# Optimization experiments

Measured on AMD Instinct MI355X. Metric: run time of the kernel, lower is better.

Reference implementation:

```python
import math
import jax, jax.numpy as jnp
from jax import lax
import numpy as np

D_MODEL = 1024
BATCH = 4
SEQ = 4096
DEPTH = 2

PLE_DIM = 256
HEAD_DIM = 64
ROPE_THETA = 10000.0
Q_BLOCK = 128
NEG = -1e30
BIG = 1e30
EPS = 1e-6
H_A = 8
W_A = H_A * HEAD_DIM
FORGET_BIAS_MEAN = 4.0
H_B = 8
G_B = 2
W_B = H_B * HEAD_DIM
KV_B = G_B * HEAD_DIM
L_CMP = 32
CMP_STRIDE = 16
CMP_HIDDEN = 256
L_SEL = 64
TOP_N = 16
SEL_Q_BLOCK = 64
WINDOW = 512
H_C = 4
DH_C = HEAD_DIM
W_C = H_C * 2 * DH_C
N_BRANCH = 3
SPLIT_SIZES = (W_A, W_A, W_A, H_A, W_A,
               W_B, KV_B, KV_B, KV_B, KV_B, KV_B, KV_B, 3 * H_B, W_B,
               2 * H_C * DH_C, 2 * H_C * DH_C, W_C, W_C,
               N_BRANCH * D_MODEL)
N_IN = sum(SPLIT_SIZES)


def rmsnorm(x, g):
    xf = x.astype(jnp.float32)
    y = xf * lax.rsqrt(jnp.mean(xf * xf, axis=-1, keepdims=True) + EPS)
    return (y * g.astype(jnp.float32)).astype(x.dtype)


def rope(t, positions):
    half = t.shape[-1] // 2
    inv_freq = ROPE_THETA ** (-jnp.arange(half, dtype=jnp.float32) / half)
    ang = positions.astype(jnp.float32)[:, :, None, None] * inv_freq
    cos, sin = jnp.cos(ang), jnp.sin(ang)
    tf = t.astype(jnp.float32)
    t1, t2 = tf[..., :half], tf[..., half:]
    return jnp.concatenate([t1 * cos - t2 * sin, t2 * cos + t1 * sin], axis=-1).astype(t.dtype)


def split_cols(proj):
    points = np.cumsum(np.array(SPLIT_SIZES))[:-1].tolist()
    return jnp.split(proj, points, axis=-1)


def forgetting_attention(q, k, v, logf):
    B, S, H, Dh = q.shape
    nb = S // Q_BLOCK
    scale = Dh ** -0.5
    c = jnp.cumsum(logf, axis=1)
    c_keys = c.transpose(0, 2, 1)
    q_blocks = q.reshape(B, nb, Q_BLOCK, H, Dh).transpose(1, 0, 2, 3, 4)
    c_blocks = c.reshape(B, nb, Q_BLOCK, H).transpose(1, 0, 3, 2)
    kpos = jnp.arange(S)

    def block(args):
        n, qi, ci = args
        s = jnp.einsum('bqhd,bkhd->bhqk', qi, k, preferred_element_type=jnp.float32) * scale
        s = s + ci[..., None] - c_keys[:, :, None, :]
        qpos = n * Q_BLOCK + jnp.arange(Q_BLOCK)
        mask = kpos[None, :] <= qpos[:, None]
        prob = jax.nn.softmax(jnp.where(mask, s, NEG), axis=-1)
        return jnp.einsum('bhqk,bkhd->bqhd', prob.astype(v.dtype), v)

    out = lax.map(block, (jnp.arange(nb), q_blocks, c_blocks))
    return out.transpose(1, 0, 2, 3, 4).reshape(B, S, H, Dh)


def compress_blocks(t, pe, w1, b1, w2):
    B, S, G, Dh = t.shape
    n_c = (S - L_CMP) // CMP_STRIDE + 1
    idx = jnp.arange(n_c)[:, None] * CMP_STRIDE + jnp.arange(L_CMP)[None, :]
    blocks = t[:, idx] + pe[None, None, :, None, :]
    flat = blocks.transpose(0, 1, 3, 2, 4).reshape(B, n_c, G, L_CMP * Dh)
    hid = jax.nn.silu(flat @ w1 + b1)
    return hid @ w2


def nsa_attention(q, q_rot, k_cmp, v_cmp, k_sel, v_sel, k_win, v_win, gates):
    B, S, H, Dh = q.shape
    G = k_sel.shape[2]
    hpg = H // G
    scale = Dh ** -0.5
    n_c = k_cmp.shape[1]
    n_sel = S // L_SEL
    top_n = min(TOP_N, n_sel)
    t = jnp.arange(S)

    qg = q.reshape(B, S, G, hpg, Dh)
    s_c = jnp.einsum('bsghd,bcgd->bghsc', qg, k_cmp, preferred_element_type=jnp.float32) * scale
    c_end = jnp.arange(n_c) * CMP_STRIDE + L_CMP - 1
    mask_c = c_end[None, :] <= t[:, None]
    p_c = jax.nn.softmax(jnp.where(mask_c, s_c, NEG), axis=-1) * mask_c
    o_cmp = jnp.einsum('bghsc,bcgd->bsghd', p_c.astype(v_cmp.dtype), v_cmp).reshape(B, S, H, Dh)

    c_start = jnp.arange(n_c) * CMP_STRIDE
    j_start = jnp.arange(n_sel) * L_SEL
    cover = ((c_start[:, None] < j_start[None, :] + L_SEL)
             & (c_start[:, None] + L_CMP > j_start[None, :])).astype(jnp.float32)
    imp = jnp.einsum('bghsc,cj->bgsj', p_c, cover)
    jj = jnp.arange(n_sel)[None, :]
    tb = (t // L_SEL)[:, None]
    valid = jj <= tb
    forced = (jj == 0) | (jj == tb) | (jj == tb - 1)
    score = jnp.where(forced, BIG, jnp.where(valid, imp, -BIG))
    _, sel_idx = lax.top_k(score, top_n)

    ks_blk = k_sel.reshape(B, n_sel, L_SEL, G, Dh).transpose(0, 3, 1, 2, 4)
    vs_blk = v_sel.reshape(B, n_sel, L_SEL, G, Dh).transpose(0, 3, 1, 2, 4)
    nqb = S // SEL_Q_BLOCK
    q_sb = q_rot.reshape(B, nqb, SEL_Q_BLOCK, G, hpg, Dh).transpose(1, 0, 3, 2, 4, 5)
    idx_sb = sel_idx.reshape(B, G, nqb, SEL_Q_BLOCK, top_n).transpose(2, 0, 1, 3, 4)
    bi = jnp.arange(B)[:, None, None, None]
    gi = jnp.arange(G)[None, :, None, None]

    def sel_block(args):
        n, qi, ii = args
        kg = ks_blk[bi, gi, ii]
        vg = vs_blk[bi, gi, ii]
        s = jnp.einsum('bgqhd,bgqnld->bghqnl', qi, kg, preferred_element_type=jnp.float32) * scale
        kpos = ii[..., None] * L_SEL + jnp.arange(L_SEL)
        qpos = n * SEL_Q_BLOCK + jnp.arange(SEL_Q_BLOCK)
        mask = kpos <= qpos[None, None, :, None, None]
        s = jnp.where(mask[:, :, None], s, NEG).reshape(B, G, hpg, SEL_Q_BLOCK, top_n * L_SEL)
        prob = jax.nn.softmax(s, axis=-1).reshape(B, G, hpg, SEL_Q_BLOCK, top_n, L_SEL)
        return jnp.einsum('bghqnl,bgqnld->bqghd', prob.astype(vg.dtype), vg)

    o_sel = lax.map(sel_block, (jnp.arange(nqb), q_sb, idx_sb))
    o_sel = o_sel.transpose(1, 0, 2, 3, 4, 5).reshape(B, S, H, Dh)

    kw_pad = jnp.pad(k_win, ((0, 0), (WINDOW, 0), (0, 0), (0, 0)))
    vw_pad = jnp.pad(v_win, ((0, 0), (WINDOW, 0), (0, 0), (0, 0)))
    nwb = S // Q_BLOCK
    q_wb = q_rot.reshape(B, nwb, Q_BLOCK, G, hpg, Dh).transpose(1, 0, 2, 3, 4, 5)
    ii_ = jnp.arange(Q_BLOCK)[:, None]
    jw = jnp.arange(Q_BLOCK + WINDOW)[None, :]
    band = (jw > ii_) & (jw <= ii_ + WINDOW)

    def win_block(args):
        n, qi = args
        kk = lax.dynamic_slice_in_dim(kw_pad, n * Q_BLOCK, Q_BLOCK + WINDOW, axis=1)
        vv = lax.dynamic_slice_in_dim(vw_pad, n * Q_BLOCK, Q_BLOCK + WINDOW, axis=1)
        s = jnp.einsum('bqghd,bkgd->bghqk', qi, kk, preferred_element_type=jnp.float32) * scale
        mask = band & (n * Q_BLOCK + jw - WINDOW >= 0)
        prob = jax.nn.softmax(jnp.where(mask, s, NEG), axis=-1)
        return jnp.einsum('bghqk,bkgd->bqghd', prob.astype(vv.dtype), vv)

    o_win = lax.map(win_block, (jnp.arange(nwb), q_wb))
    o_win = o_win.transpose(1, 0, 2, 3, 4, 5).reshape(B, S, H, Dh)

    return gates[..., 0:1] * o_cmp + gates[..., 1:2] * o_sel + gates[..., 2:3] * o_win


def differential_attention(q, k, v, lam, lam_init, subln_g):
    B, S, H, _, Dh = q.shape
    nb = S // Q_BLOCK
    scale = Dh ** -0.5
    q_blocks = q.reshape(B, nb, Q_BLOCK, H, 2, Dh).transpose(1, 0, 2, 3, 4, 5)
    kpos = jnp.arange(S)

    def block(args):
        n, qi = args
        s = jnp.einsum('bqhmd,bkhmd->bhmqk', qi, k, preferred_element_type=jnp.float32) * scale
        qpos = n * Q_BLOCK + jnp.arange(Q_BLOCK)
        mask = kpos[None, :] <= qpos[:, None]
        prob = jax.nn.softmax(jnp.where(mask, s, NEG), axis=-1)
        w = prob[:, :, 0] - lam * prob[:, :, 1]
        return jnp.einsum('bhqk,bkhe->bqhe', w.astype(v.dtype), v)

    out = lax.map(block, (jnp.arange(nb), q_blocks))
    out = out.transpose(1, 0, 2, 3, 4).reshape(B, S, H, 2 * Dh)
    return rmsnorm(out, subln_g) * (1.0 - lam_init)


def setup_inputs(seed: int = 0) -> dict:
    key = jax.random.key(seed)
    ks = jax.random.split(key, 24)
    f32 = jnp.float32

    def nrm(k, shape, scale):
        return jax.random.normal(k, shape, f32) * scale

    x = nrm(ks[0], (BATCH, SEQ, D_MODEL), 1.0)
    p = nrm(ks[1], (DEPTH, BATCH, SEQ, PLE_DIM), 1.0)
    offset = jax.random.randint(ks[2], (BATCH, 1), 0, 1024, dtype=jnp.int32)
    positions = offset + jnp.arange(SEQ, dtype=jnp.int32)[None, :]
    return {
        'x': x,
        'p': p,
        'positions': positions,
        'norm_g': 1.0 + nrm(ks[3], (DEPTH, D_MODEL), 0.02),
        'w_in': nrm(ks[4], (DEPTH, D_MODEL, N_IN), D_MODEL ** -0.5),
        'b_forget': FORGET_BIAS_MEAN + nrm(ks[5], (DEPTH, H_A), 0.5),
        'cmp_pe_k': nrm(ks[6], (DEPTH, L_CMP, HEAD_DIM), 0.1),
        'cmp_w1_k': nrm(ks[7], (DEPTH, L_CMP * HEAD_DIM, CMP_HIDDEN), (L_CMP * HEAD_DIM) ** -0.5),
        'cmp_b1_k': nrm(ks[8], (DEPTH, CMP_HIDDEN), 0.01),
        'cmp_w2_k': nrm(ks[9], (DEPTH, CMP_HIDDEN, HEAD_DIM), CMP_HIDDEN ** -0.5),
        'cmp_pe_v': nrm(ks[10], (DEPTH, L_CMP, HEAD_DIM), 0.1),
        'cmp_w1_v': nrm(ks[11], (DEPTH, L_CMP * HEAD_DIM, CMP_HIDDEN), (L_CMP * HEAD_DIM) ** -0.5),
        'cmp_b1_v': nrm(ks[12], (DEPTH, CMP_HIDDEN), 0.01),
        'cmp_w2_v': nrm(ks[13], (DEPTH, CMP_HIDDEN, HEAD_DIM), CMP_HIDDEN ** -0.5),
        'diff_lam': nrm(ks[14], (DEPTH, 4, DH_C), 0.1),
        'diff_subln_g': 1.0 + nrm(ks[15], (DEPTH, 2 * DH_C), 0.02),
        'w_br_a': nrm(ks[16], (DEPTH, W_A, D_MODEL), W_A ** -0.5),
        'w_br_b': nrm(ks[17], (DEPTH, W_B, D_MODEL), W_B ** -0.5),
        'w_br_c': nrm(ks[18], (DEPTH, W_C, D_MODEL), W_C ** -0.5),
        'w_out': nrm(ks[19], (DEPTH, D_MODEL, D_MODEL), D_MODEL ** -0.5),
        'w_ple': nrm(ks[20], (DEPTH, PLE_DIM, D_MODEL), PLE_DIM ** -0.5),
        'w_ple_gate': nrm(ks[21], (DEPTH, D_MODEL, D_MODEL), D_MODEL ** -0.5),
        'final_g': 1.0 + nrm(ks[22], (D_MODEL,), 0.02),
    }


def reference(x, p, positions, norm_g, w_in, b_forget, cmp_pe_k, cmp_w1_k, cmp_b1_k, cmp_w2_k,
              cmp_pe_v, cmp_w1_v, cmp_b1_v, cmp_w2_v, diff_lam, diff_subln_g,
              w_br_a, w_br_b, w_br_c, w_out, w_ple, w_ple_gate, final_g):
    B, S, D = x.shape
    for i in range(DEPTH):
        h = rmsnorm(x, norm_g[i])
        proj = jnp.einsum('bsd,dn->bsn', h, w_in[i])
        (qa, ka, va, fa, za,
         qb, kcb, vcb, ksb, vsb, kwb, vwb, gb, zb,
         qc, kc, vc, zc, mg) = split_cols(proj)

        logf = jax.nn.log_sigmoid(fa.astype(jnp.float32) + b_forget[i].astype(jnp.float32))
        ya = forgetting_attention(qa.reshape(B, S, H_A, HEAD_DIM), ka.reshape(B, S, H_A, HEAD_DIM),
                                  va.reshape(B, S, H_A, HEAD_DIM), logf)
        ya = ya.reshape(B, S, W_A) * jax.nn.silu(za)

# ... rest of the reference not shown
```

## Files before the change

### kernel.hip

```cpp
#include <hip/hip_runtime.h>
#include <hip/hip_cooperative_groups.h>
#include <cstdio>
#include <cstdint>

typedef unsigned short bf16;
typedef short bf16x8 __attribute__((ext_vector_type(8)));
typedef float f32x4 __attribute__((ext_vector_type(4)));
typedef float f32x16 __attribute__((ext_vector_type(16)));
typedef unsigned u32x4 __attribute__((ext_vector_type(4)));
typedef unsigned u32x2 __attribute__((ext_vector_type(2)));

constexpr int BATCH = 4, SEQ = 4096, DM = 1024, M = BATCH * SEQ, DEPTH = 2, NIN = 8992, NP = 6144;
constexpr float EPS = 1e-6f;
constexpr float LOG2E = 1.4426950408889634f;
constexpr float C2 = 0.125f * LOG2E;
constexpr size_t MiB = 1u << 20;
constexpr size_t OFF_CTL = 0;
constexpr size_t OFF_WIN = 1 * MiB, OFF_WMG = 13 * MiB, OFF_WBR = 19 * MiB, OFF_CW1 = 22 * MiB, OFF_CW2 = 24 * MiB, OFF_CB1 = 24 * MiB + 128 * 1024;
constexpr size_t OFF_WOUT = 25 * MiB, OFF_WPG = 29 * MiB, OFF_WPL = 33 * MiB;
constexpr size_t OFF_XB = 34 * MiB, OFF_ZA = 66 * MiB, OFF_ZB = 82 * MiB, OFF_ZC = 98 * MiB;
constexpr size_t OFF_COS = 114 * MiB, OFF_SIN = 116 * MiB, OFF_PB = 118 * MiB;
constexpr size_t OFF_LOGF = 134 * MiB, OFF_CF = 134 * MiB + 512 * 1024, OFF_GATES = 135 * MiB, OFF_SSP = 136 * MiB + 512 * 1024;
constexpr size_t OFF_KCMP = 136 * MiB + 768 * 1024, OFF_VCMP = 137 * MiB, OFF_SELM = 137 * MiB + 256 * 1024;
constexpr size_t OFF_QA = 139 * MiB, OFF_KA = 155 * MiB, OFF_VA = 171 * MiB, OFF_QB = 187 * MiB, OFF_QC = 203 * MiB, OFF_KC = 219 * MiB, OFF_VC = 235 * MiB;
// ... 614 lines not shown
    if constexpr (NDB == 4) { v_issue<2>(vf, vaddr); LGKM_WAIT0(); pv2(st.o[2], st.o[3], vf, pf); }
    return moved;
}
__device__ __forceinline__ void pv_only2(f32x16 (&o)[2], unsigned vaddr, const f32x16& p0, const f32x16& p1) {
    VFr vf; v_issue<0>(vf, vaddr); bf16x8 pf[4]; pack_p(pf, p0, p1); LGKM_WAIT0(); pv2(o[0], o[1], vf, pf);
}

__device__ __forceinline__ void fox_unit(unsigned char* lds, unsigned char* ws, int bh, int qb, unsigned* qc, int dry = 0) {
    int tid_o = threadIdx.x; asm volatile("" : "+v"(tid_o));
    const int tid = tid_o, lane = tid & 63, wid = __builtin_amdgcn_readfirstlane(tid >> 6), r32 = lane & 31, hi = lane >> 5;
    const unsigned lds0 = (unsigned)(uintptr_t)lds;
    const lds_cptr L = (lds_cptr)lds;
    const int qrow = 256 * qb + 32 * wid + r32, wrow0 = 256 * qb + 32 * wid;
    const int NTl = 4 * (qb + 1);
    const char* Kg = (const char*)(ws + OFF_KA) + (size_t)bh * 524288 + wid * 1024 + lane * 16;
    const char* Vg = (const char*)(ws + OFF_VA) + (size_t)bh * 524288 + wid * 1024 + lane * 16;
    const char* Cg = (const char*)(ws + OFF_CF) + (size_t)bh * 16384 + lane * 4;
    const unsigned kdst = (unsigned)__builtin_amdgcn_readfirstlane(lds0 + A_KRING + wid * 1024), vdst = (unsigned)__builtin_amdgcn_readfirstlane(lds0 + A_VRING + wid * 1024),
                   cdst = (unsigned)__builtin_amdgcn_readfirstlane(lds0 + A_CFRING + wid * 256);
#define FOX_DMA(t, slot) do { glds16(Kg + (size_t)(t) * 8192, kdst + (slot) * A_SLOT); glds16(Vg + (size_t)(t) * 8192, vdst + (slot) * A_SLOT); glds4(Cg + (size_t)(t) * 256, cdst + (slot) * 2048); } while (0)
    asm volatile("s_waitcnt vmcnt(0)" ::: "memory");
    FOX_DMA(0, 0); FOX_DMA(1, 1);
    bf16x8 qf[4];
    { const bf16* Q = (const bf16*)(ws + OFF_QA) + ((size_t)bh * 4096 + qrow) * 64 + 8 * hi;
#pragma unroll
      for (int d0 = 0; d0 < 4; ++d0) qf[d0] = *(const bf16x8*)(Q + 16 * d0); }
    FlashSt<2> st; flash_init3<2>(st);
    const int vb = lane_vbase(lane);
    const unsigned kaddr0 = lds0 + A_KRING + hi * 1024 + r32 * 16, vaddr0 = lds0 + A_VRING + vb;
    Q_TAKE(qn, qc);
    asm volatile("" : "+v"(qf[0]), "+v"(qf[1]), "+v"(qf[2]), "+v"(qf[3]), "+v"(qn));
    asm volatile("s_waitcnt vmcnt(0)" ::: "memory");
    asm volatile("s_barrier" ::: "memory");
    Q_PARK(qn);
    int slot = 0;
    for (int t = 0; t < NTl; ++t) {
        const int s2 = (slot >= 1) ? slot - 1 : 2;
        if (t + 2 < NTl) FOX_DMA(t + 2, s2);
        if (64 * t <= wrow0 + 31 && dry != 4) {
            f32x16 p0, p1;
            { const unsigned ca = lds0 + A_CFRING + slot * 2048 + wid * 256 + 16 * hi; f32x4 c0, c1, c2, c3, c4, c5, c6, c7;
              DSR128(c0, ca, 0); DSR128(c1, ca, 32); DSR128(c2, ca, 64); DSR128(c3, ca, 96); DSR128(c4, ca, 128); DSR128(c5, ca, 160); DSR128(c6, ca, 192); DSR128(c7, ca, 224);
              LGKM_WAIT0();
              p0 = __builtin_shufflevector(__builtin_shufflevector(c0, c1, 0, 1, 2, 3, 4, 5, 6, 7), __builtin_shufflevector(c2, c3, 0, 1, 2, 3, 4, 5, 6, 7), 0, 1, 2, 3, 4, 5, 6, 7, 8, 9, 10, 11, 12, 13, 14, 15);
              p1 = __builtin_shufflevector(__builtin_shufflevector(c4, c5, 0, 1, 2, 3, 4, 5, 6, 7), __builtin_shufflevector(c6, c7, 0, 1, 2, 3, 4, 5, 6, 7), 0, 1, 2, 3, 4, 5, 6, 7, 8, 9, 10, 11, 12, 13, 14, 15);
              p0 = p0 - st.m; p1 = p1 - st.m; }
            qk_tile2(p0, p1, kaddr0 + slot * A_SLOT, qf);
            if (64 * t + 63 > wrow0) {
                const int kb = 64 * t + 4 * hi;
#pragma unroll
                for (int r = 0; r < 16; ++r) { const int kv = kb + (r & 3) + 8 * (r >> 2); if (kv > qrow) p0[r] = -INFINITY; if (kv + 32 > qrow) p1[r] = -INFINITY; }
            }
            if (dry != 3) (void)flash_update3<2>(st, p0, p1, vaddr0 + slot * A_SLOT); else { st.o[0] += p0; st.o[1] += p1; }
        }
        if (dry == 2) { asm volatile("s_waitcnt lgkmcnt(0)\n\ts_barrier" ::: "memory"); } else if (t + 2 < NTl) { A_WAIT_BAR(3); } else { A_WAIT_BAR(0); }
        slot = (slot == 2) ? 0 : slot + 1;
    }
#undef FOX_DMA
    const float lt = st.l + __shfl_xor(st.l, 32), il = 1.f / lt;
    const int b = bh >> 3, h = bh & 7;
    bf16* Y = (bf16*)(ws + OFF_ZA) + (size_t)(b * 4096 + qrow) * 512 + h * 64;
    bf16* Yd = dry ? (bf16*)(ws + OFF_SELM) + (tid * 64) : Y;
#pragma unroll
    for (int db = 0; db < 2; ++db)
#pragma unroll
        for (int rq = 0; rq < 4; ++rq) { bf16* yp = Y + 32 * db + 8 * rq + 4 * hi; bf16* yo = Yd + 32 * db + 8 * rq + 4 * hi; const u32x2 z = *(const u32x2*)yp;
            const float z0 = __uint_as_float(z.x << 16), z1 = __uint_as_float(z.x & 0xffff0000u), z2 = __uint_as_float(z.y << 16), z3 = __uint_as_float(z.y & 0xffff0000u);
            u32x2 o; o.x = pk2(st.o[db][4 * rq] * il * z0, st.o[db][4 * rq + 1] * il * z1); o.y = pk2(st.o[db][4 * rq + 2] * il * z2, st.o[db][4 * rq + 3] * il * z3);
            *(u32x2*)yo = o; }
}

__device__ __forceinline__ void diff_unit(unsigned char* lds, unsigned char* ws, int bhc, int qb, const float* subg, float lam, float lam_init, unsigned* qc, bool dry = false) {
    int tid_o = threadIdx.x; asm volatile("" : "+v"(tid_o));
    const int tid = tid_o, lane = tid & 63, wid = __builtin_amdgcn_readfirstlane(tid >> 6), r32 = lane & 31, hi = lane >> 5;
    const int map = wid >> 2, wl = wid & 3;
    const unsigned lds0 = (unsigned)(uintptr_t)lds;
    const lds_cptr L = (lds_cptr)lds;
    const int b = bhc >> 2, hc = bhc & 3;
    const int qrow = 128 * qb + 32 * wl + r32, wrow0 = 128 * qb + 32 * wl;
    const int NTl = 2 * (qb + 1);
    const char* Kg = (const char*)(ws + OFF_KC) + (size_t)(b * 8 + hc * 2) * 524288 + wid * 1024 + lane * 16;
    const char* Vg = (const char*)(ws + OFF_VC) + (size_t)bhc * 1048576 + wid * 1024 + lane * 16;
    const unsigned kdst = (unsigned)__builtin_amdgcn_readfirstlane(lds0 + A_KRING + wid * 1024), vdst = (unsigned)__builtin_amdgcn_readfirstlane(lds0 + A_VRING + wid * 1024);
#define DIFF_DMA(t, slot) do { glds16(Kg + (size_t)(t) * 8192, kdst + (slot) * A_SLOT); glds16(Kg + 524288 + (size_t)(t) * 8192, kdst + (slot) * A_SLOT + 8192); \
        glds16(Vg + (size_t)(t) * 16384, vdst + (slot) * A_SLOT); glds16(Vg + (size_t)(t) * 16384 + 8192, vdst + (slot) * A_SLOT + 8192); } while (0)
    asm volatile("s_waitcnt vmcnt(0)" ::: "memory");
    DIFF_DMA(0, 0); DIFF_DMA(1, 1);
    bf16x8 qf[4];
    { const bf16* Q = (const bf16*)(ws + OFF_QC) + ((size_t)(b * 8 + hc * 2 + map) * 4096 + qrow) * 64 + 8 * hi;
#pragma unroll
      for (int d0 = 0; d0 < 4; ++d0) qf[d0] = *(const bf16x8*)(Q + 16 * d0); }
    FlashSt<4> st; flash_init3<4>(st);
    f32x16 negm;
#pragma unroll
    for (int r = 0; r < 16; ++r) negm[r] = 0.f;
    const int vb = lane_vbase(lane);
    const unsigned kaddr0 = lds0 + A_KRING + map * 8192 + hi * 1024 + r32 * 16, vaddr0 = lds0 + A_VRING + vb;
    Q_TAKE(qn, qc);
    asm volatile("" : "+v"(qf[0]), "+v"(qf[1]), "+v"(qf[2]), "+v"(qf[3]), "+v"(qn));
    asm volatile("s_waitcnt vmcnt(0)" ::: "memory");
    asm volatile("s_barrier" ::: "memory");
    Q_PARK(qn);
    int slot = 0;
    for (int t = 0; t < NTl; ++t) {
        const int s2 = (slot >= 1) ? slot - 1 : 2;
        if (t + 2 < NTl) DIFF_DMA(t + 2, s2);
        if (64 * t <= wrow0 + 31) {
            f32x16 p0 = negm, p1 = negm;
            qk_tile2(p0, p1, kaddr0 + slot * A_SLOT, qf);
            if (64 * t + 63 > wrow0) {
                const int kb = 64 * t + 4 * hi;
#pragma unroll
                for (int r = 0; r < 16; ++r) { const int kv = kb + (r & 3) + 8 * (r >> 2); if (kv > qrow) p0[r] = -INFINITY; if (kv + 32 > qrow) p1[r] = -INFINITY; }
            }
            if (flash_update3<4>(st, p0, p1, vaddr0 + slot * A_SLOT)) {
#pragma unroll
                for (int r = 0; r < 16; ++r) negm[r] = -st.m; }
        }
        if (t + 2 < NTl) { A_WAIT_BAR(4); } else { A_WAIT_BAR(0); }
        slot = (slot == 2) ? 0 : slot + 1;
    }
#undef DIFF_DMA
    const float lt = st.l + __shfl_xor(st.l, 32), il = 1.f / lt;
    LAS float* stage = (LAS float*)lds + wl * 4096 + r32;
    if (map == 1) {
#pragma unroll
        for (int db = 0; db < 4; ++db)
#pragma unroll
            for (int r = 0; r < 16; ++r) stage[(32 * db + crow(r, hi)) * 32] = st.o[db][r] * il;
    }
    asm volatile("s_waitcnt lgkmcnt(0)\n\ts_barrier" ::: "memory");
    if (map == 0) {
        float ss = 0.f;
#pragma unroll
        for (int db = 0; db < 4; ++db)
#pragma unroll
            for (int r = 0; r < 16; ++r) { const float v = st.o[db][r] * il - lam * stage[(32 * db + crow(r, hi)) * 32]; st.o[db][r] = v; ss += v * v; }
        ss += __shfl_xor(ss, 32);
        const float rs = rsqrtf(ss * (1.f / 128.f) + EPS) * (1.f - lam_init);
        bf16* Y = (bf16*)(ws + OFF_ZC) + (size_t)(b * 4096 + qrow) * 512 + hc * 128;
        bf16* Yd = dry ? (bf16*)(ws + OFF_SELM) + (tid * 128) : Y;
#pragma unroll
        for (int db = 0; db < 4; ++db)
#pragma unroll
            for (int rq = 0; rq < 4; ++rq) { const int d = 32 * db + 8 * rq + 4 * hi; bf16* yp = Y + d; bf16* yo = Yd + d; const u32x2 z = *(const u32x2*)yp; const f32x4 g = *(const f32x4*)(subg + d);
                const float z0 = __uint_as_float(z.x << 16), z1 = __uint_as_float(z.x & 0xffff0000u), z2 = __uint_as_float(z.y << 16), z3 = __uint_as_float(z.y & 0xffff0000u);
                u32x2 o; o.x = pk2(st.o[db][4 * rq] * rs * g[0] * z0, st.o[db][4 * rq + 1] * rs * g[1] * z1); o.y = pk2(st.o[db][4 * rq + 2] * rs * g[2] * z2, st.o[db][4 * rq + 3] * rs * g[3] * z3);
                *(u32x2*)yo = o; }
    }
    asm volatile("s_waitcnt lgkmcnt(0)\n\ts_barrier" ::: "memory");
}

constexpr int N_SELM = 131072 + 256, N_UMASK = N_SELM + 512, N_SEQC = N_UMASK + 16, N_SEQD = N_SEQC + 80, N_CNT = N_SEQD + 16;
template <int MODE> __device__ __forceinline__ void nsa_ring(FlashSt<2>& st, unsigned char* lds, const char* Kg, const char* Vg, unsigned kdst, unsigned vdst, int n, int seqoff,
                                                             const bf16x8 (&qf)[4], int tb, int qloc, unsigned selLo, unsigned selHi, int r32, int hi, int vb) {
    const lds_cptr L = (lds_cptr)lds;
    const LAS unsigned char* seq = (const LAS unsigned char*)(L + seqoff);
    const unsigned lds0r = (unsigned)(uintptr_t)lds;
#define NSA_DMA(j, slot) do { glds16(Kg + (size_t)(j) * 8192, kdst + (slot) * A_SLOT); glds16(Vg + (size_t)(j) * 8192, vdst + (slot) * A_SLOT); } while (0)
    asm volatile("s_waitcnt vmcnt(0)" ::: "memory");
    { const int j0 = __builtin_amdgcn_readfirstlane((int)seq[0]); NSA_DMA(j0, 0); if (n > 1) { const int j1 = __builtin_amdgcn_readfirstlane((int)seq[1]); NSA_DMA(j1, 1); } }
    A_WAIT_BAR(0);
    int slot = 0;
    f32x16 negm;
#pragma unroll
    for (int r = 0; r < 16; ++r) negm[r] = 0.f;
    for (int i = 0; i < n; ++i) {
        const int s2 = (slot >= 1) ? slot - 1 : 2;
        if (i + 2 < n) { const int j2 = __builtin_amdgcn_readfirstlane((int)seq[i + 2]); NSA_DMA(j2, s2); }
        const int j = __builtin_amdgcn_readfirstlane((int)seq[i]);
        f32x16 p0 = negm, p1 = negm;
        qk_tile2(p0, p1, lds0r + A_KRING + hi * 1024 + r32 * 16 + slot * A_SLOT, qf);
        if (j == tb) {
#pragma unroll
            for (int r = 0; r < 16; ++r) { const int kv = 4 * hi + (r & 3) + 8 * (r >> 2); if (kv > qloc) p0[r] = -INFINITY; if (kv + 32 > qloc) p1[r] = -INFINITY; }
        } else if (MODE == 0) {
            const bool sel = (((j < 32) ? (selLo >> j) : (selHi >> (j - 32))) & 1u) != 0u;
            if (!sel) {
#pragma unroll
                for (int r = 0; r < 16; ++r) { p0[r] = -INFINITY; p1[r] = -INFINITY; } }
        } else if (j == tb - 8) {
#pragma unroll
            for (int r = 0; r < 16; ++r) { const int kv = 4 * hi + (r & 3) + 8 * (r >> 2); if (kv <= qloc) p0[r] = -INFINITY; if (kv + 32 <= qloc) p1[r] = -INFINITY; }
        }
        if (flash_update3<2>(st, p0, p1, lds0r + A_VRING + vb + slot * A_SLOT)) {
#pragma unroll
            for (int r = 0; r < 16; ++r) negm[r] = -st.m; }
        if (i + 2 < n) { A_WAIT_BAR(2); } else { A_WAIT_BAR(0); }
        slot = (slot == 2) ? 0 : slot + 1;
    }
#undef NSA_DMA
}
__device__ __forceinline__ void nsa_unit(unsigned char* lds, unsigned char* ws, int bg, int tb, unsigned* qc, bool dry = false) {
    int tid_o = threadIdx.x; asm volatile("" : "+v"(tid_o));
    const int tid = tid_o, lane = tid & 63, wid = __builtin_amdgcn_readfirstlane(tid >> 6), r32 = lane & 31, hi = lane >> 5;
    const unsigned lds0 = (unsigned)(uintptr_t)lds;
    const lds_cptr L = (lds_cptr)lds;
    const int b = bg >> 1, g = bg & 1, h = 4 * g + (wid >> 1), qloc = 32 * (wid & 1) + r32, t = 64 * tb + qloc, row = b * 4096 + t;
    const unsigned kdst = (unsigned)__builtin_amdgcn_readfirstlane(lds0 + A_KRING + wid * 1024), vdst = (unsigned)__builtin_amdgcn_readfirstlane(lds0 + A_VRING + wid * 1024);
    const int vb = lane_vbase(lane);
    LAS float* imp0 = (LAS float*)(L + 32768);
    LAS float* imp1 = (LAS float*)(L + 81920);
    LAS unsigned* selm = (LAS unsigned*)(L + N_SELM);
    LAS unsigned* umask = (LAS unsigned*)(L + N_UMASK);
    const int nvmax = 4 * tb + 3, nct = (nvmax + 63) >> 6;
    asm volatile("s_waitcnt vmcnt(0)" ::: "memory");
    { const char* Kc = (const char*)(ws + OFF_KCMP) + (size_t)bg * 32768 + wid * 1024 + lane * 16; const char* Vc = (const char*)(ws + OFF_VCMP) + (size_t)bg * 32768 + wid * 1024 + lane * 16;
      for (int ct = 0; ct < nct; ++ct) { glds16(Kc + ct * 8192, kdst + ct * 8192); glds16(Vc + ct * 8192, vdst + ct * 8192); } }
    bf16x8 qf[4];
    const bf16* Qp = (const bf16*)(ws + OFF_QB) + ((size_t)(b * 8 + h) * 4096 + t) * 64 + 8 * hi;
#pragma unroll
    for (int d0 = 0; d0 < 4; ++d0) qf[d0] = *(const bf16x8*)(Qp + 16 * d0);
    const float* gt = (const float*)(ws + OFF_GATES) + (size_t)row * 24 + (h & 7) * 3;
    float g0 = gt[0], g1 = gt[1], g2 = gt[2];
    Q_TAKE(qn, qc);
    asm volatile("" : "+v"(qf[0]), "+v"(qf[1]), "+v"(qf[2]), "+v"(qf[3]), "+v"(g0), "+v"(g1), "+v"(g2), "+v"(qn));
    A_WAIT_BAR(0);
    Q_PARK(qn);
    const int nv = (t >= 31) ? ((t - 31) >> 4) + 1 : 0;
    f32x16 y[2];
    {
        float m = -1e30f, l = 0.f;
        for (int ct = 0; ct < nct; ++ct) {
            f32x16 p0, p1;
#pragma unroll
            for (int r = 0; r < 16; ++r) { p0[r] = 0.f; p1[r] = 0.f; }
            qk_tile2(p0, p1, lds0 + A_KRING + hi * 1024 + r32 * 16 + ct * 8192, qf);
            const int cb = 64 * ct + 4 * hi;
#pragma unroll
            for (int r = 0; r < 16; ++r) { const int c = cb + (r & 3) + 8 * (r >> 2); if (c >= nv) p0[r] = -INFINITY; if (c + 32 >= nv) p1[r] = -INFINITY; }
            const float rm = rowmax32(p0, p1), mn = fmaxf(m, rm);
            float ls = 0.f;
#pragma unroll
            for (int r = 0; r < 16; ++r) ls += __builtin_amdgcn_exp2f(p0[r] - mn) + __builtin_amdgcn_exp2f(p1[r] - mn);
            l = l * __builtin_amdgcn_exp2f(m - mn) + ls; m = mn;
        }
        const float lt = l + __shfl_xor(l, 32), il = lt > 0.f ? 1.f / lt : 0.f;
        f32x16 oc[2];
#pragma unroll
        for (int r = 0; r < 16; ++r) { oc[0][r] = 0.f; oc[1][r] = 0.f; }
        float carry = 0.f;
        LAS float* ih = ((wid >> 1) == 0 ? imp0 : imp1 + ((wid >> 1) - 1) * 4096) + qloc * 64;
        const int isw = qloc ^ (hi << 5);
        for (int ct = 0; ct < nct; ++ct) {
            f32x16 p0, p1;
#pragma unroll
            for (int r = 0; r < 16; ++r) { p0[r] = 0.f; p1[r] = 0.f; }
            qk_tile2(p0, p1, lds0 + A_KRING + hi * 1024 + r32 * 16 + ct * 8192, qf);
            const int cb = 64 * ct + 4 * hi;
#pragma unroll
            for (int r = 0; r < 16; ++r) { const int c = cb + (r & 3) + 8 * (r >> 2);
                p0[r] = (c >= nv) ? 0.f : __builtin_amdgcn_exp2f(p0[r] - m) * il; p1[r] = (c + 32 >= nv) ? 0.f : __builtin_amdgcn_exp2f(p1[r] - m) * il; }
            {
                float qs[8], px[8];
#pragma unroll
                for (int k = 0; k < 4; ++k) { qs[k] = (p0[4 * k] + p0[4 * k + 1]) + (p0[4 * k + 2] + p0[4 * k + 3]); qs[4 + k] = (p1[4 * k] + p1[4 * k + 1]) + (p1[4 * k + 2] + p1[4 * k + 3]);
                    px[k] = __shfl_xor(p0[4 * k + 3], 32); px[4 + k] = __shfl_xor(p1[4 * k + 3], 32); }
#pragma unroll
                for (int k = 0; k < 8; ++k) { const float prev = k ? px[k - 1] : carry; ih[(16 * ct + 2 * k + hi) ^ isw] = qs[k] + (hi ? px[k] : prev); }
                carry = px[7];
            }
            pv_only2(oc, lds0 + A_VRING + vb + ct * 8192, p0, p1);
        }
#pragma unroll
        for (int r = 0; r < 16; ++r) { y[0][r] = g0 * oc[0][r]; y[1][r] = g0 * oc[1][r]; }
    }
    asm volatile("s_waitcnt lgkmcnt(0)\n\ts_barrier" ::: "memory");
    {
        const int q = lane, part = wid, j0 = 8 * part;
        LAS float* s0 = imp0 + q * 64;
        float sc[8];
#pragma unroll
        for (int i = 0; i < 8; ++i) { const int j = j0 + i; const bool forced = (j == 0) || (j == tb) || (j == tb - 1);
            const int c = (j ^ ((j & 1) << 5)) ^ q;
            const float sm = (s0[c] + imp1[q * 64 + c]) + (imp1[4096 + q * 64 + c] + imp1[8192 + q * 64 + c]);
            sc[i] = forced ? 1e30f : (j <= tb ? sm : -1e30f); }
#pragma unroll
        for (int i = 0; i < 8; ++i) { const int j = j0 + i; s0[(j ^ ((j & 1) << 5)) ^ q] = sc[i]; }
        asm volatile("s_waitcnt lgkmcnt(0)\n\ts_barrier" ::: "memory");
        int rank[8];
#pragma unroll
        for (int i = 0; i < 8; ++i) rank[i] = 0;
        const int kend = tb + 1, e1 = j0 < kend ? j0 : kend, e2 = j0 + 8 < kend ? j0 + 8 : kend;
#pragma unroll 4
        for (int k = 0; k < e1; ++k) { const float sk = s0[(k ^ ((k & 1) << 5)) ^ q];
#pragma unroll
            for (int i = 0; i < 8; ++i) rank[i] += (sk >= sc[i]) ? 1 : 0; }
        for (int k = e1; k < e2; ++k) { const float sk = s0[(k ^ ((k & 1) << 5)) ^ q];
#pragma unroll
            for (int i = 0; i < 8; ++i) rank[i] += (sk > sc[i] || (sk == sc[i] && k < j0 + i)) ? 1 : 0; }
#pragma unroll 4
        for (int k = e2; k < kend; ++k) { const float sk = s0[(k ^ ((k & 1) << 5)) ^ q];
#pragma unroll
            for (int i = 0; i < 8; ++i) rank[i] += (sk > sc[i]) ? 1 : 0; }
        unsigned bits = 0u, ub = 0u;
#pragma unroll
        for (int i = 0; i < 8; ++i) { const bool in = rank[i] < 16; bits |= in ? (1u << i) : 0u; ub |= (__builtin_amdgcn_ballot_w64(in) != 0ull) ? (1u << i) : 0u; }
        ((LAS unsigned char*)selm)[q * 8 + part] = (unsigned char)bits;
        if (lane == 0) ((LAS unsigned char*)umask)[part] = (unsigned char)ub;
        asm volatile("s_waitcnt lgkmcnt(0)\n\ts_barrier" ::: "memory");
        if (tid == 0) {
            LAS unsigned char* sq = (LAS unsigned char*)(L + N_SEQC); LAS unsigned char* sd = (LAS unsigned char*)(L + N_SEQD); LAS int* cnt = (LAS int*)(L + N_CNT);
            const unsigned long long um = ((unsigned long long)umask[1] << 32) | umask[0];
            int n = 0; sq[n++] = (unsigned char)tb;
            for (int j = 0; j < tb; ++j) if ((um >> j) & 1ull) sq[n++] = (unsigned char)j;
            cnt[0] = n;
            int n2 = 0; sd[n2++] = (unsigned char)tb;
            for (int j = (tb >= 8 ? tb - 8 : 0); j < tb; ++j) sd[n2++] = (unsigned char)j;
            cnt[1] = n2;
        }
        asm volatile("s_waitcnt lgkmcnt(0)\n\ts_barrier" ::: "memory");
    }
    const unsigned selLo = selm[qloc * 2], selHi = selm[qloc * 2 + 1];
    const int nC = __builtin_amdgcn_readfirstlane(((const LAS int*)(L + N_CNT))[0]), nD = __builtin_amdgcn_readfirstlane(((const LAS int*)(L + N_CNT))[1]);
    { const float* cs = (const float*)(ws + OFF_COS) + (size_t)row * 32 + 4 * hi; const float* sn = (const float*)(ws + OFF_SIN) + (size_t)row * 32 + 4 * hi;
#pragma unroll
      for (int d0 = 0; d0 < 4; ++d0) { const f32x4 c = *(const f32x4*)(cs + 8 * d0), s = *(const f32x4*)(sn + 8 * d0); u32x4 w = __builtin_bit_cast(u32x4, qf[d0]); u32x4 o;
#pragma unroll
          for (int e = 0; e < 4; ++e) { const float x1 = __uint_as_float(w[e] << 16), x2 = __uint_as_float(w[e] & 0xffff0000u); o[e] = pk2(x1 * c[e] - x2 * s[e], x2 * c[e] + x1 * s[e]); }
          qf[d0] = __builtin_bit_cast(bf16x8, o); } }
    asm volatile("" : "+v"(qf[0]), "+v"(qf[1]), "+v"(qf[2]), "+v"(qf[3]));
    {
        FlashSt<2> st; flash_init3<2>(st);
        const char* Kg = (const char*)(ws + OFF_KSEL) + (size_t)bg * 524288 + wid * 1024 + lane * 16; const char* Vg = (const char*)(ws + OFF_VSEL) + (size_t)bg * 524288 + wid * 1024 + lane * 16;
        nsa_ring<0>(st, lds, Kg, Vg, kdst, vdst, nC, N_SEQC, qf, tb, qloc, selLo, selHi, r32, hi, vb);
        const float lt = st.l + __shfl_xor(st.l, 32), sc = g1 / lt;
#pragma unroll
        for (int r = 0; r < 16; ++r) { y[0][r] += sc * st.o[0][r]; y[1][r] += sc * st.o[1][r]; }
    }
    {
        FlashSt<2> st; flash_init3<2>(st);
        const char* Kg = (const char*)(ws + OFF_KWIN) + (size_t)bg * 524288 + wid * 1024 + lane * 16; const char* Vg = (const char*)(ws + OFF_VWIN) + (size_t)bg * 524288 + wid * 1024 + lane * 16;
        nsa_ring<1>(st, lds, Kg, Vg, kdst, vdst, nD, N_SEQD, qf, tb, qloc, selLo, selHi, r32, hi, vb);
        const float lt = st.l + __shfl_xor(st.l, 32), sc = g2 / lt;
#pragma unroll
        for (int r = 0; r < 16; ++r) { y[0][r] += sc * st.o[0][r]; y[1][r] += sc * st.o[1][r]; }
    }
    bf16* Y = (bf16*)(ws + OFF_ZB) + (size_t)row * 512 + h * 64;
    bf16* Yd = dry ? (bf16*)(ws + OFF_SELM) + (tid * 64) : Y;
#pragma unroll
    for (int db = 0; db < 2; ++db)
#pragma unroll
        for (int rq = 0; rq < 4; ++rq) { bf16* yp = Y + 32 * db + 8 * rq + 4 * hi; bf16* yo = Yd + 32 * db + 8 * rq + 4 * hi; const u32x2 z = *(const u32x2*)yp;
            const float z0 = __uint_as_float(z.x << 16), z1 = __uint_as_float(z.x & 0xffff0000u), z2 = __uint_as_float(z.y << 16), z3 = __uint_as_float(z.y & 0xffff0000u);
            u32x2 o; o.x = pk2(y[db][4 * rq] * z0, y[db][4 * rq + 1] * z1); o.y = pk2(y[db][4 * rq + 2] * z2, y[db][4 * rq + 3] * z3);
            *(u32x2*)yo = o; }
}

__device__ __forceinline__ void compress_unit(unsigned char* lds, unsigned char* ws, int kv, int bg, int rc) {
    int tid_o = threadIdx.x; asm volatile("" : "+v"(tid_o));
    const int tid = tid_o, lane = tid & 63, wid = __builtin_amdgcn_readfirstlane(tid >> 6), r32 = lane & 31, hi = lane >> 5;
    const unsigned lds0 = (unsigned)(uintptr_t)lds;
    { const char* Ab = (const char*)(ws + (kv ? OFF_VCB : OFF_KCB)) + ((size_t)bg * 4096 + 512 * rc) * 128;
      asm volatile("s_waitcnt vmcnt(0)" ::: "memory");
#pragma unroll
      for (int i = 0; i < 9; ++i) { const int q = (i * 8 + wid) * 64 + lane, blk = q / 129, qq = q - blk * 129; const int sg = blk * 128 + (qq < 128 ? qq : 127);
          glds16(Ab + (size_t)sg * 16, (unsigned)__builtin_amdgcn_readfirstlane(lds0 + (i * 8 + wid) * 1024)); }
      asm volatile("s_waitcnt vmcnt(0)\n\ts_barrier" ::: "memory"); }
    const bf16* Bp = (const bf16*)(ws + OFF_CW1) + (size_t)kv * 256 * 2048 + ((size_t)wid * 128 * 64 + lane) * 8;
    const lds_cptr Al = (lds_cptr)lds + 2064 * r32 + 16 * hi;
    f32x16 acc;
#pragma unroll
    for (int r = 0; r < 16; ++r) acc[r] = 0.f;
#pragma unroll 8
    for (int l = 0; l < 32; ++l) {
        const lds_cptr ap = Al + l * 128 + (l >> 4) * 16;
#pragma unroll
        for (int q = 0; q < 4; ++q) {
            const bf16x8 a = *(const LAS bf16x8*)(ap + q * 32), w = *(const bf16x8*)(Bp + (size_t)(4 * l + q) * 512);
            acc = __builtin_amdgcn_mfma_f32_32x32x16_bf16(w, a, acc, 0, 0, 0);
        }
    }
    const float* cb = (const float*)(ws + OFF_CB1) + kv * 256 + 32 * wid + 4 * hi;
    bf16x8 hf[2];
    { float hv[16];
#pragma unroll
      for (int rq = 0; rq < 4; ++rq) { const f32x4 bb = *(const f32x4*)(cb + 8 * rq);
#pragma unroll
          for (int e = 0; e < 4; ++e) hv[4 * rq + e] = siluf_(acc[4 * rq + e] + bb[e]); }
      u32x4 w0, w1;
      w0.x = pk2(hv[0], hv[1]); w0.y = pk2(hv[2], hv[3]); w0.z = pk2(hv[4], hv[5]); w0.w = pk2(hv[6], hv[7]);
      w1.x = pk2(hv[8], hv[9]); w1.y = pk2(hv[10], hv[11]); w1.z = pk2(hv[12], hv[13]); w1.w = pk2(hv[14], hv[15]);
      hf[0] = __builtin_bit_cast(bf16x8, w0); hf[1] = __builtin_bit_cast(bf16x8, w1); }
    const bf16* W2 = (const bf16*)(ws + OFF_CW2) + (size_t)kv * 64 * 256 + 32 * wid + 4 * hi;
    f32x16 po[2];
#pragma unroll
    for (int dbk = 0; dbk < 2; ++dbk) {
#pragma unroll
        for (int r = 0; r < 16; ++r) po[dbk][r] = 0.f;
#pragma unroll
        for (int s = 0; s < 2; ++s) {
            const bf16* wr = W2 + (size_t)(32 * dbk + r32) * 256 + 16 * s;
            const u32x2 lo = *(const u32x2*)wr, hh = *(const u32x2*)(wr + 8);
            u32x4 wv; wv.x = lo.x; wv.y = lo.y; wv.z = hh.x; wv.w = hh.y;
            po[dbk] = __builtin_amdgcn_mfma_f32_32x32x16_bf16(__builtin_bit_cast(bf16x8, wv), hf[s], po[dbk], 0, 0, 0);
        }
    }
    LAS float* part = (LAS float*)lds;
    __syncthreads();
#pragma unroll
    for (int dbk = 0; dbk < 2; ++dbk)
#pragma unroll
        for (int r = 0; r < 16; ++r) part[(wid * 64 + 32 * dbk + crow(r, hi)) * 32 + r32] = po[dbk][r];
    __syncthreads();
    {
        const int row = tid & 31, d4 = tid >> 5, cc = 32 * rc + row;
        float o[4];
#pragma unroll
        for (int e = 0; e < 4; ++e) { float sum = 0.f;
#pragma unroll
            for (int w = 0; w < 8; ++w) sum += part[(w * 64 + 4 * d4 + e) * 32 + row];
            o[e] = (cc < 255) ? sum : 0.f; }
        bf16* dst = (bf16*)(ws + (kv ? OFF_VCMP : OFF_KCMP)) + (size_t)bg * 16384 + (kv ? vtile_off(cc, 4 * d4) : ktile_off(cc, 4 * d4));
        store_bf<4>(dst, o);
    }
    __syncthreads();
}
__device__ __forceinline__ void cumsum_unit(unsigned char* lds, unsigned char* ws, int bh) {
    int tid_o = threadIdx.x; asm volatile("" : "+v"(tid_o));
    const int tid = tid_o, lane = tid & 63, wid = tid >> 6, b = bh >> 3, h = bh & 7;
    const float* lf = (const float*)(ws + OFF_LOGF) + ((size_t)(b * 4096 + 8 * tid)) * 8 + h;
    float v[8]; float s = 0.f;
#pragma unroll
    for (int i = 0; i < 8; ++i) { s += lf[i * 8]; v[i] = s; }
    float incl = s;
#pragma unroll
    for (int of = 1; of < 64; of <<= 1) { const float t = __shfl_up(incl, of); if (lane >= of) incl += t; }
    LAS float* wsum = (LAS float*)lds;
    __syncthreads();
    if (lane == 63) wsum[wid] = incl;
    __syncthreads();
    float base = incl - s;
    for (int w = 0; w < wid; ++w) base += wsum[w];
    float* cf = (float*)(ws + OFF_CF) + (size_t)bh * 4096 + 8 * tid;
    f32x4 o0 = {-(base + v[0]), -(base + v[1]), -(base + v[2]), -(base + v[3])}, o1 = {-(base + v[4]), -(base + v[5]), -(base + v[6]), -(base + v[7])};
    *(f32x4*)cf = o0; *(f32x4*)(cf + 4) = o1;
    __syncthreads();
}

constexpr size_t OFF_BAR = OFF_CTL + 131072;
constexpr size_t OFF_Q = OFF_CTL + 0x28000;
constexpr int LDS_BARST = 131072 + 64;
#define XB_TMO      128
#define XB_XCNT(j)  (256  + 64 * (j))
#define XB_XSUB(j)  (1280 + 64 * (j))
#define XB_XGEN(j)  (2304 + 64 * (j))
#define XB_TOP      3328
#define XB_TOPGEN   3392
#define XCD_BAR_WORDS 3456
#define XB_SPIN_CAP (1u << 18)

__device__ __forceinline__ unsigned xb_ld(unsigned* p)              { return __hip_atomic_load(p, __ATOMIC_RELAXED, __HIP_MEMORY_SCOPE_AGENT); }
__device__ __forceinline__ unsigned xb_add(unsigned* p, unsigned v) { return __hip_atomic_fetch_add(p, v, __ATOMIC_RELAXED, __HIP_MEMORY_SCOPE_AGENT); }
__device__ __forceinline__ unsigned xb_xcc_id() { return (unsigned)__builtin_amdgcn_s_getreg((3 << 11) | 20) & 0xFu; }
#define XB_SPIN(cond, bar) do { unsigned _sp = 0; while (cond) { __builtin_amdgcn_s_sleep(1); \
    if ((++_sp & 255u) == 0u) { if (xb_ld(&(bar)[XB_TMO])) break; if (_sp > XB_SPIN_CAP) { atomicAdd(&(bar)[XB_TMO], 1u); break; } } } } while (0)

struct XcdBarrier {
    unsigned* bar; unsigned x;
    volatile LAS unsigned* st;
};

__device__ __forceinline__ XcdBarrier xcd_barrier_post(unsigned* bar, volatile LAS unsigned* st) {
    XcdBarrier b; b.bar = bar; b.x = xb_xcc_id(); b.st = st;
    if (threadIdx.x == 0) (void)xb_add(&bar[XB_XCNT(b.x)], 1u);
    return b;
}
__device__ __forceinline__ void xcd_barrier_complete(unsigned* bar, unsigned x, unsigned& nloc, unsigned& nx) {
    const unsigned G = gridDim.x * gridDim.y * gridDim.z;
    unsigned sum, cnt, mine, sp = 0u;
    for (;;) {
        sum = 0u; cnt = 0u; mine = 0u;
#pragma unroll
        for (unsigned j = 0; j < 16; ++j) { const unsigned c = xb_ld(&bar[XB_XCNT(j)]); sum += c; cnt += (c > 0u) ? 1u : 0u; mine = (j == x) ? c : mine; }
        if (sum == G) break;
        __builtin_amdgcn_s_sleep(1);
        if ((++sp & 255u) == 0u) { if (xb_ld(&bar[XB_TMO])) break; if (sp > XB_SPIN_CAP) { atomicAdd(&bar[XB_TMO], 1u); break; } }
    }
    nloc = mine > 0u ? mine : 1u; nx = cnt > 0u ? cnt : 1u;
}

__device__ __forceinline__ void xcd_barrier(const XcdBarrier& b) {
    asm volatile("s_waitcnt vmcnt(0)" ::: "memory");
    __syncthreads();
    if (threadIdx.x == 0) {
        unsigned* bar = b.bar;
// ... 291 lines not shown
```

Before: 2.149 ms.

## Prefetch NSA ring tiles across selected/window phases and hoist rope loads

The selected-branch ring now takes its first K/V tile, the diagonal block tb, issued before the importance/top-k selection phase. Its tail iterations prefetch the first two sliding-window tiles into the shared three-slot ring, so the window phase starts without a full drain and refill. The rope cos/sin loads are also issued earlier, overlapping with the selection work. This removes pipeline bubbles at phase boundaries, but it couples slot state across two rings and keeps rope values in registers longer, which raises register pressure.

```diff
diff --git a/kernel.hip b/kernel.hip
--- a/kernel.hip
+++ b/kernel.hip
@@ -790,22 +790,26 @@
 }
 
 constexpr int N_SELM = 131072 + 256, N_UMASK = N_SELM + 512, N_SEQC = N_UMASK + 16, N_SEQD = N_SEQC + 80, N_CNT = N_SEQD + 16;
-template <int MODE> __device__ __forceinline__ void nsa_ring(FlashSt<2>& st, unsigned char* lds, const char* Kg, const char* Vg, unsigned kdst, unsigned vdst, int n, int seqoff,
-                                                             const bf16x8 (&qf)[4], int tb, int qloc, unsigned selLo, unsigned selHi, int r32, int hi, int vb) {
+template <int MODE> __device__ __forceinline__ void nsa_ring(FlashSt<2>& st, int& slot, unsigned char* lds, const char* Kg, const char* Vg, int nt, int t0, int t1,
+                                                             unsigned kdst, unsigned vdst, int n, int seqoff, const bf16x8 (&qf)[4], int tb, int qloc, unsigned selLo, unsigned selHi, int r32, int hi, int vb) {
     const lds_cptr L = (lds_cptr)lds;
     const LAS unsigned char* seq = (const LAS unsigned char*)(L + seqoff);
     const unsigned lds0r = (unsigned)(uintptr_t)lds;
-#define NSA_DMA(j, slot) do { glds16(Kg + (size_t)(j) * 8192, kdst + (slot) * A_SLOT); glds16(Vg + (size_t)(j) * 8192, vdst + (slot) * A_SLOT); } while (0)
-    asm volatile("s_waitcnt vmcnt(0)" ::: "memory");
-    { const int j0 = __builtin_amdgcn_readfirstlane((int)seq[0]); NSA_DMA(j0, 0); if (n > 1) { const int j1 = __builtin_amdgcn_readfirstlane((int)seq[1]); NSA_DMA(j1, 1); } }
-    A_WAIT_BAR(0);
-    int slot = 0;
+#define NSA_DMA(j, sl) do { glds16(Kg + (size_t)(j) * 8192, kdst + (sl) * A_SLOT); glds16(Vg + (size_t)(j) * 8192, vdst + (sl) * A_SLOT); } while (0)
+#define NSA_DMAT(j, sl) do { glds16(Kg + (OFF_KWIN - OFF_KSEL) + (size_t)(j) * 8192, kdst + (sl) * A_SLOT); glds16(Vg + (OFF_VWIN - OFF_VSEL) + (size_t)(j) * 8192, vdst + (sl) * A_SLOT); } while (0)
+    if constexpr (MODE == 0) {
+        const int s1 = (slot == 2) ? 0 : slot + 1;
+        if (n > 1) { const int j1 = __builtin_amdgcn_readfirstlane((int)seq[1]); NSA_DMA(j1, s1); } else { NSA_DMAT(t0, s1); }
+        A_WAIT_BAR(0);
+    }
     f32x16 negm;
 #pragma unroll
     for (int r = 0; r < 16; ++r) negm[r] = 0.f;
     for (int i = 0; i < n; ++i) {
         const int s2 = (slot >= 1) ? slot - 1 : 2;
-        if (i + 2 < n) { const int j2 = __builtin_amdgcn_readfirstlane((int)seq[i + 2]); NSA_DMA(j2, s2); }
+        bool issued = false;
+        if (i + 2 < n) { const int j2 = __builtin_amdgcn_readfirstlane((int)seq[i + 2]); NSA_DMA(j2, s2); issued = true; }
+        else if (MODE == 0 && i + 2 - n < nt) { const int jt = (i + 2 - n == 0) ? t0 : t1; NSA_DMAT(jt, s2); issued = true; }
         const int j = __builtin_amdgcn_readfirstlane((int)seq[i]);
         f32x16 p0 = negm, p1 = negm;
         qk_tile2(p0, p1, lds0r + A_KRING + hi * 1024 + r32 * 16 + slot * A_SLOT, qf);
@@ -824,10 +828,11 @@
         if (flash_update3<2>(st, p0, p1, lds0r + A_VRING + vb + slot * A_SLOT)) {
 #pragma unroll
             for (int r = 0; r < 16; ++r) negm[r] = -st.m; }
-        if (i + 2 < n) { A_WAIT_BAR(2); } else { A_WAIT_BAR(0); }
+        if (issued) { A_WAIT_BAR(2); } else { A_WAIT_BAR(0); }
         slot = (slot == 2) ? 0 : slot + 1;
     }
 #undef NSA_DMA
+#undef NSA_DMAT
 }
 __device__ __forceinline__ void nsa_unit(unsigned char* lds, unsigned char* ws, int bg, int tb, unsigned* qc, bool dry = false) {
     int tid_o = threadIdx.x; asm volatile("" : "+v"(tid_o));
@@ -904,6 +909,12 @@
         for (int r = 0; r < 16; ++r) { y[0][r] = g0 * oc[0][r]; y[1][r] = g0 * oc[1][r]; }
     }
     asm volatile("s_waitcnt lgkmcnt(0)\n\ts_barrier" ::: "memory");
+    const char* KgC = (const char*)(ws + OFF_KSEL) + (size_t)bg * 524288 + wid * 1024 + lane * 16; const char* VgC = (const char*)(ws + OFF_VSEL) + (size_t)bg * 524288 + wid * 1024 + lane * 16;
+    glds16(KgC + (size_t)tb * 8192, kdst); glds16(VgC + (size_t)tb * 8192, vdst);
+    f32x4 rc[4], rsn[4];
+    { const float* cs = (const float*)(ws + OFF_COS) + (size_t)row * 32 + 4 * hi; const float* sn = (const float*)(ws + OFF_SIN) + (size_t)row * 32 + 4 * hi;
+#pragma unroll
+      for (int d0 = 0; d0 < 4; ++d0) { rc[d0] = *(const f32x4*)(cs + 8 * d0); rsn[d0] = *(const f32x4*)(sn + 8 * d0); } }
     {
         const int q = lane, part = wid, j0 = 8 * part;
         LAS float* s0 = imp0 + q * 64;
@@ -951,25 +962,24 @@
     }
     const unsigned selLo = selm[qloc * 2], selHi = selm[qloc * 2 + 1];
     const int nC = __builtin_amdgcn_readfirstlane(((const LAS int*)(L + N_CNT))[0]), nD = __builtin_amdgcn_readfirstlane(((const LAS int*)(L + N_CNT))[1]);
-    { const float* cs = (const float*)(ws + OFF_COS) + (size_t)row * 32 + 4 * hi; const float* sn = (const float*)(ws + OFF_SIN) + (size_t)row * 32 + 4 * hi;
-#pragma unroll
-      for (int d0 = 0; d0 < 4; ++d0) { const f32x4 c = *(const f32x4*)(cs + 8 * d0), s = *(const f32x4*)(sn + 8 * d0); u32x4 w = __builtin_bit_cast(u32x4, qf[d0]); u32x4 o;
+    {
+#pragma unroll
+      for (int d0 = 0; d0 < 4; ++d0) { const f32x4 c = rc[d0], s = rsn[d0]; u32x4 w = __builtin_bit_cast(u32x4, qf[d0]); u32x4 o;
 #pragma unroll
           for (int e = 0; e < 4; ++e) { const float x1 = __uint_as_float(w[e] << 16), x2 = __uint_as_float(w[e] & 0xffff0000u); o[e] = pk2(x1 * c[e] - x2 * s[e], x2 * c[e] + x1 * s[e]); }
           qf[d0] = __builtin_bit_cast(bf16x8, o); } }
     asm volatile("" : "+v"(qf[0]), "+v"(qf[1]), "+v"(qf[2]), "+v"(qf[3]));
+    int slot = 0;
     {
         FlashSt<2> st; flash_init3<2>(st);
-        const char* Kg = (const char*)(ws + OFF_KSEL) + (size_t)bg * 524288 + wid * 1024 + lane * 16; const char* Vg = (const char*)(ws + OFF_VSEL) + (size_t)bg * 524288 + wid * 1024 + lane * 16;
-        nsa_ring<0>(st, lds, Kg, Vg, kdst, vdst, nC, N_SEQC, qf, tb, qloc, selLo, selHi, r32, hi, vb);
+        nsa_ring<0>(st, slot, lds, KgC, VgC, nD < 2 ? nD : 2, tb, tb >= 8 ? tb - 8 : 0, kdst, vdst, nC, N_SEQC, qf, tb, qloc, selLo, selHi, r32, hi, vb);
         const float lt = st.l + __shfl_xor(st.l, 32), sc = g1 / lt;
 #pragma unroll
         for (int r = 0; r < 16; ++r) { y[0][r] += sc * st.o[0][r]; y[1][r] += sc * st.o[1][r]; }
     }
     {
         FlashSt<2> st; flash_init3<2>(st);
-        const char* Kg = (const char*)(ws + OFF_KWIN) + (size_t)bg * 524288 + wid * 1024 + lane * 16; const char* Vg = (const char*)(ws + OFF_VWIN) + (size_t)bg * 524288 + wid * 1024 + lane * 16;
-        nsa_ring<1>(st, lds, Kg, Vg, kdst, vdst, nD, N_SEQD, qf, tb, qloc, selLo, selHi, r32, hi, vb);
+        nsa_ring<1>(st, slot, lds, KgC + (OFF_KWIN - OFF_KSEL), VgC + (OFF_VWIN - OFF_VSEL), 0, 0, 0, kdst, vdst, nD, N_SEQD, qf, tb, qloc, selLo, selHi, r32, hi, vb);
         const float lt = st.l + __shfl_xor(st.l, 32), sc = g2 / lt;
 #pragma unroll
         for (int r = 0; r < 16; ++r) { y[0][r] += sc * st.o[0][r]; y[1][r] += sc * st.o[1][r]; }
```

New measurement: 2.158 ms (median of 2 runs). No clear change (+0.5%).
